# Optimization experiments

Hardware: AMD Instinct MI355X
Metric: run time of the kernel (lower is better)

## Reference

```python
"""Two layers of a hybrid bidirectional encoder trunk applied to two request groups with shared weights.

Inputs:
  x_prompt (BATCH, SEQ, D_MODEL), x_sample (DEC_BATCH, DEC_SEQ, D_MODEL)
  per-layer weights stacked on a leading DEPTH axis.
Outputs:
  (y_prompt (BATCH, SEQ, D_MODEL), y_sample (DEC_BATCH, DEC_SEQ, D_MODEL))

Each layer: x + RMSNorm_post(W_o( sum_b sigmoid(m_b) * P_b(branch_b * silu(g_b)) )), where all
branch inputs, SiLU gates and merge gates come from ONE projection of RMSNorm_pre(x):
  A: 2-D neighbourhood attention on a (ROWS x GRID_W) token grid, window min(8,ROWS) x 16, clamped
     at borders, learned per-head 2-D relative position bias.
  B: FNet mixing: real part of the 2-D DFT over (positions, group channels) per channel group.
  C: Conformer convolution module: GLU -> centred depthwise conv (width 31) -> LayerNorm -> swish,
     with its final pointwise projection being the branch projection P_C.
"""
import jax, jax.numpy as jnp
from jax import lax
import numpy as np

D_MODEL = 1024
BATCH = 32
SEQ = 2048
DEPTH = 2
DEC_BATCH = 4
DEC_SEQ = 8192

GRID_W = 64
WIN_R = 8
WIN_C = 16
NA_HEADS = 8
NA_HEAD_DIM = 64
NA_WIDTH = NA_HEADS * NA_HEAD_DIM
FT_GROUPS = 4
FT_GROUP_DIM = 64
FT_WIDTH = FT_GROUPS * FT_GROUP_DIM
CV_WIDTH = 256
CV_KERNEL = 31
NORM_EPS = 1e-6
NEG_INF = -1e30
SPLIT_SIZES = (NA_WIDTH, NA_WIDTH, NA_WIDTH, NA_WIDTH,
               FT_WIDTH, FT_WIDTH,
               CV_WIDTH, CV_WIDTH, CV_WIDTH,
               D_MODEL, D_MODEL, D_MODEL)
D_IN = sum(SPLIT_SIZES)


def rms_norm(x, g):
    x32 = x.astype(jnp.float32)
    y = x32 * lax.rsqrt(jnp.mean(x32 * x32, axis=-1, keepdims=True) + NORM_EPS)
    return (y * g.astype(jnp.float32)).astype(x.dtype)


def layer_norm(x, g, b):
    x32 = x.astype(jnp.float32)
    mu = jnp.mean(x32, axis=-1, keepdims=True)
    xc = x32 - mu
    var = jnp.mean(xc * xc, axis=-1, keepdims=True)
    y = xc * lax.rsqrt(var + NORM_EPS) * g.astype(jnp.float32) + b.astype(jnp.float32)
    return y.astype(x.dtype)


def neighbourhood_attention(q, k, v, rel_pos_bias):
    b, l = q.shape[0], q.shape[1]
    rows = l // GRID_W
    wr = min(WIN_R, rows)
    qg = q.reshape(b, rows, GRID_W, NA_HEADS, NA_HEAD_DIM) * (NA_HEAD_DIM ** -0.5)
    kg = k.reshape(b, rows, GRID_W, NA_HEADS, NA_HEAD_DIM)
    vg = v.reshape(b, rows, GRID_W, NA_HEADS, NA_HEAD_DIM)
    col = jnp.arange(GRID_W)
    c_start = jnp.clip(col - WIN_C // 2, 0, GRID_W - WIN_C)
    col_valid = (col[None, :] >= c_start[:, None]) & (col[None, :] < c_start[:, None] + WIN_C)
    dc_idx = jnp.clip(col[None, :] - col[:, None] + WIN_C - 1, 0, 2 * WIN_C - 2)
    bias_c = rel_pos_bias[:, :, dc_idx]

    def row_block(r):
        r_start = jnp.clip(r - wr // 2, 0, rows - wr)
        k_blk = lax.dynamic_slice_in_dim(kg, r_start, wr, axis=1)
        v_blk = lax.dynamic_slice_in_dim(vg, r_start, wr, axis=1)
        q_row = lax.dynamic_index_in_dim(qg, r, axis=1, keepdims=False)
        dr_idx = r_start + jnp.arange(wr) - r + WIN_R - 1
        bias = jnp.take(bias_c, dr_idx, axis=1).transpose(0, 2, 1, 3)
        s = jnp.einsum('bqhd,bikhd->bhqik', q_row, k_blk).astype(jnp.float32)
        s = s + bias[None].astype(jnp.float32)
        s = jnp.where(col_valid[None, None, :, None, :], s, NEG_INF)
        p = jax.nn.softmax(s.reshape(b, NA_HEADS, GRID_W, wr * GRID_W), axis=-1)
        p = p.reshape(b, NA_HEADS, GRID_W, wr, GRID_W).astype(v.dtype)
        return jnp.einsum('bhqik,bikhd->bqhd', p, v_blk)

    out = lax.map(row_block, jnp.arange(rows))
    return out.transpose(1, 0, 2, 3, 4).reshape(b, l, NA_WIDTH)


def fourier_mix(u):
    b, l, _ = u.shape
    ug = u.reshape(b, l, FT_GROUPS, FT_GROUP_DIM).astype(jnp.float32)
    f = jnp.fft.fft2(ug, axes=(1, 3), norm="ortho").real
    return f.reshape(b, l, FT_WIDTH).astype(u.dtype)


def conformer_conv(u_val, u_glu_gate, dw_w, dw_b, ln_g, ln_b):
    h = u_val * jax.nn.sigmoid(u_glu_gate)
    h = lax.conv_general_dilated(
        h, dw_w.astype(h.dtype)[:, None, :], window_strides=(1,),
        padding=[(CV_KERNEL // 2, CV_KERNEL // 2)],
        dimension_numbers=('NWC', 'WIO', 'NWC'), feature_group_count=CV_WIDTH) + dw_b
    return jax.nn.silu(layer_norm(h, ln_g, ln_b))


def encoder_layer(x, pre_g, post_g, w_in, rpb, dw_w, dw_b, cn_g, cn_b, w_a, w_b, w_c, w_o):
    b, l, _ = x.shape
    h = rms_norm(x, pre_g)
    z = h @ w_in
    split_pts = np.cumsum(SPLIT_SIZES)[:-1].tolist()
    (q, k, v, gate_a, u_b, gate_b, c_val, c_glu, gate_c,
     merge_a, merge_b, merge_c) = jnp.split(z, split_pts, axis=-1)
    heads = lambda t: t.reshape(b, l, NA_HEADS, NA_HEAD_DIM)
    y_a = neighbourhood_attention(heads(q), heads(k), heads(v), rpb) * jax.nn.silu(gate_a)
    y_b = fourier_mix(u_b) * jax.nn.silu(gate_b)
    y_c = conformer_conv(c_val, c_glu, dw_w, dw_b, cn_g, cn_b) * jax.nn.silu(gate_c)
    merged = (jax.nn.sigmoid(merge_a) * (y_a @ w_a)
              + jax.nn.sigmoid(merge_b) * (y_b @ w_b)
              + jax.nn.sigmoid(merge_c) * (y_c @ w_c))
    return x + rms_norm(merged @ w_o, post_g)


def setup_inputs(seed: int = 0) -> dict:
    key = jax.random.key(seed)
    ks = jax.random.split(key, 16)
    f32 = jnp.float32
    nrm = lambda k, shape, scale: (jax.random.normal(k, shape, f32) * scale).astype(f32)
    return {
        "x_prompt": nrm(ks[0], (BATCH, SEQ, D_MODEL), 1.0),
        "x_sample": nrm(ks[1], (DEC_BATCH, DEC_SEQ, D_MODEL), 1.0),
        "pre_norm_g": 1.0 + nrm(ks[2], (DEPTH, D_MODEL), 0.05),
        "post_norm_g": 1.0 + nrm(ks[3], (DEPTH, D_MODEL), 0.05),
        "w_in": nrm(ks[4], (DEPTH, D_MODEL, D_IN), D_MODEL ** -0.5),
        "rel_pos_bias": nrm(ks[5], (DEPTH, NA_HEADS, 2 * WIN_R - 1, 2 * WIN_C - 1), 0.5),
        "c_dw_w": nrm(ks[6], (DEPTH, CV_KERNEL, CV_WIDTH), CV_KERNEL ** -0.5),
        "c_dw_b": nrm(ks[7], (DEPTH, CV_WIDTH), 0.02),
        "c_norm_g": 1.0 + nrm(ks[8], (DEPTH, CV_WIDTH), 0.05),
        "c_norm_b": nrm(ks[9], (DEPTH, CV_WIDTH), 0.02),
        "w_a_out": nrm(ks[10], (DEPTH, NA_WIDTH, D_MODEL), NA_WIDTH ** -0.5),
        "w_b_out": nrm(ks[11], (DEPTH, FT_WIDTH, D_MODEL), FT_WIDTH ** -0.5),
        "w_c_out": nrm(ks[12], (DEPTH, CV_WIDTH, D_MODEL), CV_WIDTH ** -0.5),
        "w_o": nrm(ks[13], (DEPTH, D_MODEL, D_MODEL), D_MODEL ** -0.5),
    }


def reference(x_prompt, x_sample, pre_norm_g, post_norm_g, w_in, rel_pos_bias, c_dw_w, c_dw_b,
              c_norm_g, c_norm_b, w_a_out, w_b_out, w_c_out, w_o):
    y_prompt = x_prompt
    y_sample = x_sample
    for i in range(DEPTH):
        params = (pre_norm_g[i], post_norm_g[i], w_in[i], rel_pos_bias[i], c_dw_w[i], c_dw_b[i],
                  c_norm_g[i], c_norm_b[i], w_a_out[i], w_b_out[i], w_c_out[i], w_o[i])
        y_prompt = encoder_layer(y_prompt, *params)
        y_sample = encoder_layer(y_sample, *params)
    return (y_prompt, y_sample)
```

## Files before the change

### kernel.hip

```cpp
#include <hip/hip_runtime.h>
#include <hip/hip_cooperative_groups.h>
#include <cstdio>
#include <cstdint>
namespace cg = cooperative_groups;

#ifndef MK_ONE_LAUNCH
#define MK_ONE_LAUNCH 1
#endif

#ifndef PH_MASK
#define PH_MASK 0xFFFF
#endif
#define PHON(k) (((PH_MASK) >> (k)) & 1)
#define LAS __attribute__((address_space(3)))
typedef unsigned short bf16_t;
typedef short bf16x8 __attribute__((ext_vector_type(8)));
typedef short s16x4 __attribute__((ext_vector_type(4)));
typedef float f32x4 __attribute__((ext_vector_type(4)));
typedef unsigned u32x4 __attribute__((ext_vector_type(4)));
typedef unsigned u32x2 __attribute__((ext_vector_type(2)));

constexpr int DM = 1024;
constexpr int MP = 65536;
constexpr int MTOK = 98304;
constexpr int DIN = 6400;
constexpr int NG1 = 2560;
constexpr int ZMW = 1536;
constexpr int NYQ = 49152;
constexpr float EPS = 1e-6f;

constexpr size_t MiB = 1u << 20;
constexpr size_t WS_WIN = 0;
constexpr size_t WS_WG = 10 * MiB;
constexpr size_t WS_WM = 14 * MiB;
constexpr size_t WS_WA = 26 * MiB;
constexpr size_t WS_WB = 28 * MiB;
constexpr size_t WS_WC = 29 * MiB;
constexpr size_t WS_WO = 30 * MiB;
constexpr size_t WS_T = 34 * MiB;
constexpr size_t WS_RS = 35 * MiB;
constexpr size_t WS_SS = 35 * MiB + 512 * 1024;
constexpr size_t WS_XB = 36 * MiB;
constexpr size_t WS_ZM = 228 * MiB;
constexpr size_t WS_ZT = 516 * MiB;
constexpr size_t WS_YQ = 708 * MiB;
constexpr size_t WS_Y = 804 * MiB;
constexpr size_t WS_END = 996 * MiB;

constexpr int NWAVES = 8;
constexpr int LDS_BYTES = 147456;

__device__ __forceinline__ unsigned f2bf(float f) { unsigned u = __builtin_bit_cast(unsigned, f); return (u + 0x7fffu + ((u >> 16) & 1u)) >> 16; }
__device__ __forceinline__ unsigned pk2(float lo, float hi) { unsigned r; asm("v_cvt_pk_bf16_f32 %0, %1, %2" : "=v"(r) : "v"(lo), "v"(hi)); return r; }
__device__ __forceinline__ float bf2f(unsigned b) { return __builtin_bit_cast(float, b << 16); }
__device__ __forceinline__ float bflo(unsigned w) { return __builtin_bit_cast(float, w << 16); }
__device__ __forceinline__ float bfhi(unsigned w) { return __builtin_bit_cast(float, w & 0xffff0000u); }
__device__ __forceinline__ float sigmoidf_(float x) { return __builtin_amdgcn_rcpf(1.0f + __expf(-x)); }
__device__ __forceinline__ float siluf_(float x) { return x * __builtin_amdgcn_rcpf(1.0f + __expf(-x)); }
__device__ __forceinline__ float wave_sum(float v) {
#pragma unroll
    for (int o = 1; o < 64; o <<= 1) v += __shfl_xor(v, o);
    return v;
}
#define LDS_WAIT() asm volatile("s_waitcnt lgkmcnt(0)" ::: "memory")
#define GAS __attribute__((address_space(1)))

namespace pg8 {
constexpr int BM = 256, BK = 64, HALF = 128, HTB = HALF * BK * 2, STAGE_BYTES = 8 * HTB, NXCD = 8, WGM = 8;
__device__ __forceinline__ int lds_byte(int r, int c) { const int st = (r >> 4) * 2 + (c >> 5), rr = r & 15, cc = c & 31, ob = rr * 64 + cc * 2; return st * 1024 + (ob ^ (((ob >> 9) & 1) << 5)); }
__device__ __forceinline__ void stage_rc(int b, int& R, int& C) { const int st = b / 1024, sb = b % 1024, swz = sb ^ (((sb >> 9) & 1) << 5); R = (st >> 1) * 16 + swz / 64; C = (st & 1) * 32 + (swz % 64) / 2; }

__device__ __forceinline__ int perm32(int rho) { const int n = rho >> 4, i = rho & 15; return 8 * (i >> 2) + 4 * n + (i & 3); }
struct Unit { int pm, pn; };
struct Gemm { const bf16_t* A; const bf16_t* Bt; int M, N, K, lda, ldb; };

struct StaticOrder {
    int nM, nN, nwg, G, c;
    __device__ __forceinline__ void init(int M, int N, int G_, int c_) { nM = M / BM; nN = N / BM; nwg = nM * nN; G = G_; c = c_; }
    __device__ __forceinline__ bool next(int i, Unit& u) const {
        const long L = (long)i * G + c; if (L >= nwg) return false;
        int wgid = (int)L; { const int q = nwg / NXCD, r = nwg % NXCD, xcd = wgid % NXCD, off = wgid / NXCD; wgid = (xcd < r ? xcd * (q + 1) : r * (q + 1) + (xcd - r) * q) + off; }
        const int nig = WGM * nN, gid = wgid / nig, fm = gid * WGM, gsz = (nM - fm) < WGM ? (nM - fm) : WGM;
        u.pm = fm + ((wgid % nig) % gsz); u.pn = (wgid % nig) / gsz; return true;
    }
};

struct SingleUnit { Unit u; __device__ bool next(int i, Unit& o) const { if (i) return false; o = u; return true; } };
template <class Epi, class Sched, bool ALIGN_EPI>
__device__ __forceinline__ void gemm_phase(LAS unsigned char* lds, const Gemm g, const Sched& S, const Epi& E) {
    int tid = threadIdx.x; asm volatile("" : "+v"(tid));
    const int wid = __builtin_amdgcn_readfirstlane(tid >> 6), lane = tid & 63, wr = wid >> 2, wc = wid & 3, fr = lane & 15, fq = lane >> 4;
    const int K = g.K, nt = K / BK;
    unsigned voffA[2], voffB[2];
#pragma unroll
    for (int i = 0; i < 2; ++i) { int R, C; stage_rc(tid * 16 + i * 8192, R, C);
        const int Rb = (R & ~31) + perm32(R & 31);
        voffA[i] = (unsigned)(R * g.lda + C) * 2u; voffB[i] = (unsigned)(Rb * g.ldb + C) * 2u; }
    const size_t kstep = (size_t)(BK * 2);
    const size_t hstepA = (size_t)HALF * g.lda * 2, hstepB = (size_t)HALF * g.ldb * 2;
    const size_t tstepA = 2 * hstepA, tstepB = 2 * hstepB;
    const unsigned ldsw = (unsigned)wid * 1024u;
    const int aoff = lds_byte(wr * 64 + fr, fq * 8), boff = lds_byte(wc * 32 + fr, fq * 8);
#define PG8_SA(b, h) (((b) * 2 + (h)) * HTB)
#define PG8_SB(b, h) ((4 + (b) * 2 + (h)) * HTB)
#define PG8_STAGE(bufoff, gbase, voff) do { _Pragma("unroll") for (int _i = 0; _i < 2; ++_i) \
        __builtin_amdgcn_global_load_lds((const unsigned*)((const char*)(gbase) + (voff)[_i]), (LAS unsigned*)(lds + (bufoff) + ldsw + _i * 8192), 16, 0, 0); } while (0)
#define PG8_LDA(dst, b, h) do { _Pragma("unroll") for (int m = 0; m < 4; ++m) _Pragma("unroll") for (int k = 0; k < 2; ++k) dst[m][k] = *(const LAS bf16x8*)(lds + PG8_SA(b, h) + aoff + m * 2048 + k * 1024); } while (0)
#define PG8_LDB(dst, b, h) do { _Pragma("unroll") for (int n = 0; n < 2; ++n) _Pragma("unroll") for (int k = 0; k < 2; ++k) dst[n][k] = *(const LAS bf16x8*)(lds + PG8_SB(b, h) + boff + n * 2048 + k * 1024); } while (0)
#define PG8_MMA(ai, bj, At, Bt) do { __builtin_amdgcn_s_setprio(1); _Pragma("unroll") for (int m = 0; m < 4; ++m) _Pragma("unroll") for (int n = 0; n < 2; ++n) _Pragma("unroll") for (int k = 0; k < 2; ++k) \
        acc[ai][bj][m][n] = __builtin_amdgcn_mfma_f32_16x16x32_bf16(Bt[n][k], At[m][k], acc[ai][bj][m][n], 0, 0, 0); __builtin_amdgcn_s_setprio(0); } while (0)
#define PG8_WAIT_V(n) asm volatile("s_waitcnt vmcnt(" #n ")" ::: "memory")
#define PG8_WAIT_L(n) asm volatile("s_waitcnt lgkmcnt(" #n ")" ::: "memory")
#define PG8_BAR __builtin_amdgcn_s_barrier()
#define PG8_SCHED __builtin_amdgcn_sched_barrier(0)
    Unit cur, nxt; int ui = 0;
    if (!S.next(0, cur)) return;
    f32x4 acc[2][2][4][2];
#pragma unroll
    for (int a = 0; a < 2; ++a)
#pragma unroll
        for (int b = 0; b < 2; ++b)
#pragma unroll
            for (int m = 0; m < 4; ++m)
#pragma unroll
                for (int n = 0; n < 2; ++n) acc[a][b][m][n] = (f32x4){0.f, 0.f, 0.f, 0.f};
    bf16x8 At[4][2], B0[2][2], B1[2][2];
    const char* cA = (const char*)g.A + (size_t)cur.pm * tstepA; const char* cB = (const char*)g.Bt + (size_t)cur.pn * tstepB;
    PG8_STAGE(PG8_SB(0, 0), cB, voffB); PG8_STAGE(PG8_SB(0, 1), cB + hstepB, voffB); PG8_STAGE(PG8_SA(0, 0), cA, voffA); PG8_STAGE(PG8_SA(0, 1), cA + hstepA, voffA);
    if (wr == 1) PG8_BAR;
    PG8_WAIT_V(2); PG8_BAR;
    PG8_STAGE(PG8_SB(1, 0), cB + kstep, voffB); PG8_STAGE(PG8_SA(1, 0), cA + kstep, voffA); PG8_STAGE(PG8_SB(1, 1), cB + hstepB + kstep, voffB);
    PG8_WAIT_V(6); PG8_BAR;
    for (;;) {
// ... 219 lines not shown
    const float* rs; bf16_t* PT; bf16_t* MT; bf16_t* MG;
    __device__ __forceinline__ void operator()(const f32x4 (&acc)[2][2][4][2], const UnitX& u, int wr, int wc, int fr_, int fq_) const {
        int fr = fr_, fq = fq_; asm volatile("" : "+v"(fr), "+v"(fq));
        if ((u.seg & 1) == 0) {
            EPI_ROWS_BEGIN
            EPI_COLS8_BEGIN
                u32x4 w; w.x = pk2(v0[0], v0[1]); w.y = pk2(v0[2], v0[3]); w.z = pk2(v1[0], v1[1]); w.w = pk2(v1[2], v1[3]);
                *(GAS u32x4*)(PT + (size_t)(row - u.pm * BM) * 256 + col) = w;
            EPI_END
        } else {
            const int mode = u.seg >> 1;
            GAS bf16_t* dst = (mode == 2) ? (GAS bf16_t*)MG + (size_t)u.pm * BM * DM + u.pn * BM : (GAS bf16_t*)MT;
            const int dld = (mode == 2) ? DM : 256;
            const int rl0 = wr * 64 + fr, c0 = wc * 32 + 8 * fq;
#pragma unroll
            for (int ai = 0; ai < 2; ++ai) {
                u32x4 pv[4][2], mv[4][2];
#pragma unroll
                for (int m = 0; m < 4; ++m)
#pragma unroll
                    for (int bj = 0; bj < 2; ++bj) pv[m][bj] = *(const GAS u32x4*)(PT + (size_t)(ai * HALF + rl0 + m * 16) * 256 + bj * HALF + c0);
                if (mode != 0) {
#pragma unroll
                    for (int m = 0; m < 4; ++m)
#pragma unroll
                        for (int bj = 0; bj < 2; ++bj) mv[m][bj] = *(const GAS u32x4*)(MT + (size_t)(ai * HALF + rl0 + m * 16) * 256 + bj * HALF + c0);
                } else {
#pragma unroll
                    for (int m = 0; m < 4; ++m)
#pragma unroll
                        for (int bj = 0; bj < 2; ++bj) mv[m][bj] = (u32x4){0u, 0u, 0u, 0u};
                }
                __builtin_amdgcn_sched_barrier(0);
#pragma unroll
                for (int m = 0; m < 4; ++m)
#pragma unroll
                    for (int bj = 0; bj < 2; ++bj) {
                        const f32x4 v0 = acc[ai][bj][m][0], v1 = acc[ai][bj][m][1]; const u32x4 p = pv[m][bj], q = mv[m][bj];
                        const float r0 = bflo(q.x) + bflo(p.x) * sigmoidf_(v0[0]), r1 = bfhi(q.x) + bfhi(p.x) * sigmoidf_(v0[1]), r2 = bflo(q.y) + bflo(p.y) * sigmoidf_(v0[2]), r3 = bfhi(q.y) + bfhi(p.y) * sigmoidf_(v0[3]);
                        const float r4 = bflo(q.z) + bflo(p.z) * sigmoidf_(v1[0]), r5 = bfhi(q.z) + bfhi(p.z) * sigmoidf_(v1[1]), r6 = bflo(q.w) + bflo(p.w) * sigmoidf_(v1[2]), r7 = bfhi(q.w) + bfhi(p.w) * sigmoidf_(v1[3]);
                        u32x4 w; w.x = pk2(r0, r1); w.y = pk2(r2, r3); w.z = pk2(r4, r5); w.w = pk2(r6, r7);
                        *(GAS u32x4*)(dst + (size_t)(ai * HALF + rl0 + m * 16) * dld + bj * HALF + c0) = w;
                    }
                __builtin_amdgcn_sched_barrier(0);
            }
        }
    }
};
struct EpiG5 {
    bf16_t* O; float* ss;
    __device__ __forceinline__ void operator()(const f32x4 (&acc)[2][2][4][2], const Unit& u, int wr, int wc, int fr, int fq) const {
        EPI_ROWS_BEGIN float q = 0.f;
        EPI_COLS8_BEGIN
            u32x4 w; w.x = pk2(v0[0], v0[1]); w.y = pk2(v0[2], v0[3]); w.z = pk2(v1[0], v1[1]); w.w = pk2(v1[2], v1[3]);
            *(GAS u32x4*)((GAS bf16_t*)O + (size_t)row * DM + u.pn * BM + col) = w;
            q += ((v0[0] * v0[0] + v0[1] * v0[1]) + (v0[2] * v0[2] + v0[3] * v0[3])) + ((v1[0] * v1[0] + v1[1] * v1[1]) + (v1[2] * v1[2] + v1[3] * v1[3]));
        }
            q += __shfl_xor(q, 16); q += __shfl_xor(q, 32);
            if (fq == 0) atomicAdd(ss + row, q);
        }
    }
};
}

__device__ __forceinline__ void transpose_item(const float* W, int K, int pitch, int c0, int ncols, bf16_t* WT, int row_off, const float* g, float scale, LAS float* scr, int item, int lane) {
    const int nblk = ncols / 32, kb = item / nblk, nb = item % nblk, k0 = 64 * kb, n0 = 32 * nb;
#pragma unroll 8
    for (int i = 0; i < 32; ++i) { const int kk = 2 * i + (lane >> 5); float w = W[(size_t)(k0 + kk) * pitch + c0 + n0 + (lane & 31)] * scale; if (g) w *= g[k0 + kk]; scr[kk * 33 + (lane & 31)] = w; }
    LDS_WAIT(); asm volatile("" ::: "memory");
    const int c = lane & 7;
#pragma unroll
    for (int j = 0; j < 4; ++j) { const int n = (lane >> 3) + 8 * j; const LAS float* s = scr + (8 * c) * 33 + n;
        u32x4 o; o.x = pk2(s[0 * 33], s[1 * 33]); o.y = pk2(s[2 * 33], s[3 * 33]); o.z = pk2(s[4 * 33], s[5 * 33]); o.w = pk2(s[6 * 33], s[7 * 33]);
        *(u32x4*)(WT + (size_t)(row_off + n0 + n) * K + k0 + 8 * c) = o; }
    LDS_WAIT(); asm volatile("" ::: "memory");
}

struct Args { const float* in[14]; float* out; unsigned char* ws; int ph_lo, ph_hi; };

__device__ __forceinline__ void grid_row_info(int gr, int& seqbase, int& r, int& nrows) {
    if (gr < 1024) { seqbase = (gr >> 5) << 11; r = gr & 31; nrows = 32; } else { const int g2 = gr - 1024; seqbase = MP + ((g2 >> 7) << 13); r = g2 & 127; nrows = 128; }
}

constexpr int AT_KSLOT = 9216, AT_VSLOT = 8704, AT_VOFF = 73728, AT_BOFF = 143360;
__device__ __forceinline__ void attn_fill_issue(const GAS bf16_t* ZM, const GAS bf16_t* ZT, int tok0, int head, int tid, u32x4& kreg, u32x4& vreg) {
    kreg = *(const GAS u32x4*)(ZM + (size_t)(tok0 + (tid >> 3)) * ZMW + 512 + head * 64 + (tid & 7) * 8);
    vreg = *(const GAS u32x4*)(ZT + ((size_t)(tok0 >> 6) * 512 + head * 64) * 64 + tid * 8);
}
__device__ __forceinline__ void attn_fill_write(LAS unsigned char* lds, int slot, int tid, const u32x4 kreg, const u32x4 vreg) {
    *(LAS u32x4*)(lds + slot * AT_KSLOT + (tid >> 3) * 144 + (tid & 7) * 16) = kreg;
    LAS u32x2* vp = (LAS u32x2*)(lds + AT_VOFF + slot * AT_VSLOT + (tid >> 3) * 136 + (tid & 7) * 16);
    u32x2 a; a.x = vreg.x; a.y = vreg.y; u32x2 b; b.x = vreg.z; b.y = vreg.w;
    vp[0] = a; vp[1] = b;
}
__device__ __forceinline__ void attn_row_lds(LAS unsigned char* lds, int seqbase, int r, int rs, int head, int lane, int wave, const bf16x8 bq0, const bf16x8 bq1, GAS bf16_t* Y, const unsigned (&bcp)[32]) {
    const int g = wave & 3, dh = wave >> 2;
    const int qi = lane & 15, h4 = lane >> 4;
    const int cs = (g == 0) ? 0 : (g == 1) ? 8 : (g == 2) ? 24 : 32;
    const int qc = 16 * g + qi;
    const int qtok = seqbase + r * 64 + qc;
    f32x4 S[16];
    float mx = -3.0e38f;
#pragma unroll
    for (int hb = 0; hb < 2; ++hb) {
        bf16x8 ak[8][2];
#pragma unroll
        for (int tt = 0; tt < 8; ++tt) {
            const int t = hb * 8 + tt, kr = t >> 1, hf = t & 1;
            const int slot = (rs + kr) & 7;
            const LAS unsigned char* kp = lds + slot * AT_KSLOT + (cs + 16 * hf + qi) * 144 + h4 * 16;
            ak[tt][0] = *(const LAS bf16x8*)kp; ak[tt][1] = *(const LAS bf16x8*)(kp + 64);
        }
        __builtin_amdgcn_sched_barrier(0);
#pragma unroll
        for (int tt = 0; tt < 8; ++tt) {
            const int t = hb * 8 + tt;
            f32x4 s = {0.f, 0.f, 0.f, 0.f};
            s = __builtin_amdgcn_mfma_f32_16x16x32_bf16(ak[tt][0], bq0, s, 0, 0, 0);
            s = __builtin_amdgcn_mfma_f32_16x16x32_bf16(ak[tt][1], bq1, s, 0, 0, 0);
            s[0] += bflo(bcp[2 * t]); s[1] += bfhi(bcp[2 * t]); s[2] += bflo(bcp[2 * t + 1]); s[3] += bfhi(bcp[2 * t + 1]);
            mx = fmaxf(mx, fmaxf(fmaxf(s[0], s[1]), fmaxf(s[2], s[3])));
            S[t] = s;
        }
        __builtin_amdgcn_sched_barrier(0);
    }
    u32x2 vf[2][8][2];
#pragma unroll
    for (int dti = 0; dti < 2; ++dti)
#pragma unroll
        for (int kr = 0; kr < 8; ++kr) {
            const int slot = (rs + kr) & 7;
            const LAS unsigned char* vp = lds + AT_VOFF + slot * AT_VSLOT + ((2 * dh + dti) * 16 + qi) * 136 + (cs + 4 * h4) * 2;
            vf[dti][kr][0] = *(const LAS u32x2*)vp; vf[dti][kr][1] = *(const LAS u32x2*)(vp + 32);
        }
    __builtin_amdgcn_sched_barrier(0);
    mx = fmaxf(mx, __shfl_xor(mx, 16)); mx = fmaxf(mx, __shfl_xor(mx, 32));
    float sum = 0.f;
    bf16x8 pf[8];
#pragma unroll
    for (int kr = 0; kr < 8; ++kr) {
        const f32x4 a = S[kr * 2], b = S[kr * 2 + 1];
        const float p0 = __expf(a[0] - mx), p1 = __expf(a[1] - mx), p2 = __expf(a[2] - mx), p3 = __expf(a[3] - mx);
        const float p4 = __expf(b[0] - mx), p5 = __expf(b[1] - mx), p6 = __expf(b[2] - mx), p7 = __expf(b[3] - mx);
        sum += ((p0 + p1) + (p2 + p3)) + ((p4 + p5) + (p6 + p7));
        u32x4 w; w.x = pk2(p0, p1); w.y = pk2(p2, p3); w.z = pk2(p4, p5); w.w = pk2(p6, p7);
        pf[kr] = __builtin_bit_cast(bf16x8, w);
    }
    sum += __shfl_xor(sum, 16); sum += __shfl_xor(sum, 32);
    const float inv = __builtin_amdgcn_rcpf(sum);
    GAS bf16_t* yp = Y + (size_t)qtok * DM + head * 64 + 4 * h4;
#pragma unroll
    for (int dti = 0; dti < 2; ++dti) {
        const int dt = 2 * dh + dti;
        f32x4 o = {0.f, 0.f, 0.f, 0.f};
#pragma unroll
        for (int kr = 0; kr < 8; ++kr) {
            u32x4 w; w.x = vf[dti][kr][0].x; w.y = vf[dti][kr][0].y; w.z = vf[dti][kr][1].x; w.w = vf[dti][kr][1].y;
            o = __builtin_amdgcn_mfma_f32_16x16x32_bf16(__builtin_bit_cast(bf16x8, w), pf[kr], o, 0, 0, 0);
        }
        u32x2 w; w.x = pk2(o[0] * inv, o[1] * inv); w.y = pk2(o[2] * inv, o[3] * inv);
        *(GAS u32x2*)(yp + dt * 16) = w;
    }
}
__device__ __forceinline__ void attn_unit(LAS unsigned char* lds, int seqbase, int nrows, int ra, int rb, int head, int tid, int lane, int wave,
                                          const bf16_t* ZM_, const bf16_t* ZT_, bf16_t* Y_, const float* rpb) {
    const GAS bf16_t* ZM = (const GAS bf16_t*)ZM_; const GAS bf16_t* ZT = (const GAS bf16_t*)ZT_; GAS bf16_t* Y = (GAS bf16_t*)Y_;
    int rs = ra - 4; rs = rs < 0 ? 0 : rs; rs = rs > nrows - 8 ? nrows - 8 : rs;
    {   u32x4 kreg[8], vreg[8];
#pragma unroll
        for (int k = 0; k < 8; ++k) attn_fill_issue(ZM, ZT, seqbase + (rs + k) * 64, head, tid, kreg[k], vreg[k]);
        LAS float* bw = (LAS float*)(lds + AT_BOFF);
        if (tid < 465) bw[tid] = rpb[head * 465 + tid];
#pragma unroll
        for (int k = 0; k < 8; ++k) attn_fill_write(lds, (rs + k) & 7, tid, kreg[k], vreg[k]);
    }
    const GAS bf16_t* qbase = ZM + (size_t)(seqbase + 16 * (wave & 3) + (lane & 15)) * ZMW + head * 64 + 8 * (lane >> 4);
    bf16x8 q0 = *(const GAS bf16x8*)(qbase + (size_t)ra * 64 * ZMW), q1 = *(const GAS bf16x8*)(qbase + (size_t)ra * 64 * ZMW + 32);
    __syncthreads();
    unsigned bcp[32]; int cdelta = 1000;
#pragma unroll
    for (int i = 0; i < 32; ++i) bcp[i] = 0u;
#pragma unroll 1
    for (int r = ra; r < rb; ++r) {
        if (rs - r != cdelta) {
            cdelta = rs - r;
            const LAS float* bias = (const LAS float*)(lds + AT_BOFF);
            const int g_ = wave & 3, qi_ = lane & 15, h4_ = lane >> 4, cs_ = (g_ == 0) ? 0 : (g_ == 1) ? 8 : (g_ == 2) ? 24 : 32, qc_ = 16 * g_ + qi_;
            int cst_ = qc_ - 8; cst_ = cst_ < 0 ? 0 : cst_; cst_ = cst_ > 48 ? 48 : cst_;
#pragma unroll
            for (int t = 0; t < 16; ++t) {
                float bv[4];
#pragma unroll
                for (int e = 0; e < 4; ++e) {
                    const int kc = cs_ + 16 * (t & 1) + 4 * h4_ + e; int dc = kc - qc_ + 15; dc = dc < 0 ? 0 : dc; dc = dc > 30 ? 30 : dc;
                    const float b = bias[(cdelta + (t >> 1) + 7) * 31 + dc];
                    bv[e] = ((kc >= cst_) && (kc < cst_ + 16)) ? b : -1.0e30f;
                }
                bcp[2 * t] = pk2(bv[0], bv[1]); bcp[2 * t + 1] = pk2(bv[2], bv[3]);
            }
        }
        const int rq = (r + 1 < rb) ? r + 1 : r;
        const bf16x8 nq0 = *(const GAS bf16x8*)(qbase + (size_t)rq * 64 * ZMW), nq1 = *(const GAS bf16x8*)(qbase + (size_t)rq * 64 * ZMW + 32);
        int rsn = r + 1 - 4; rsn = rsn < 0 ? 0 : rsn; rsn = rsn > nrows - 8 ? nrows - 8 : rsn;
        const bool adv = (r + 1 < rb) && (rsn != rs);
        u32x4 kreg = {0u, 0u, 0u, 0u}, vreg = {0u, 0u, 0u, 0u};
        if (adv) attn_fill_issue(ZM, ZT, seqbase + (rsn + 7) * 64, head, tid, kreg, vreg);
        attn_row_lds(lds, seqbase, r, rs, head, lane, wave, q0, q1, Y, bcp);
        LDS_WAIT(); __builtin_amdgcn_s_barrier(); asm volatile("" ::: "memory");
        if (adv) attn_fill_write(lds, (rsn + 7) & 7, tid, kreg, vreg);
        LDS_WAIT(); __builtin_amdgcn_s_barrier(); asm volatile("" ::: "memory");
        rs = rsn; q0 = nq0; q1 = nq1;
    }
}

#define DFT4(r0, i0, r1, i1, r2, i2, r3, i3) do { \
    const float ar_ = r0 + r2, ai_ = i0 + i2, br_ = r0 - r2, bi_ = i0 - i2, cr_ = r1 + r3, ci_ = i1 + i3, dr_ = r1 - r3, di_ = i1 - i3; \
    r0 = ar_ + cr_; i0 = ai_ + ci_; r1 = br_ + di_; i1 = bi_ - dr_; r2 = ar_ - cr_; i2 = ai_ - ci_; r3 = br_ - di_; i3 = bi_ + dr_; } while (0)
template <int R, int NU>
__device__ __forceinline__ void butterfly_unit(int tok0, int rowbase  , int p0, int t, const bf16_t* ZT_, bf16_t* YQ_, const float (&twr)[2][R], const float (&twi)[2][R]) {
    const GAS unsigned* zre = (const GAS unsigned*)((const GAS bf16_t*)ZT_ + (size_t)MTOK * 512 + ((size_t)(tok0 >> 9) * 512 + p0) * 512) + t;
    const GAS unsigned* zim = zre + 256 * 256;
    float xr[NU][2][R], xi[NU][2][R];
#pragma unroll
    for (int u = 0; u < NU; ++u)
#pragma unroll
        for (int s = 0; s < R; ++s) {
            const unsigned wr_ = zre[(size_t)s * 512 * 256 + u * 256], wi_ = zim[(size_t)s * 512 * 256 + u * 256];
            xr[u][0][s] = bflo(wr_); xr[u][1][s] = bfhi(wr_); xi[u][0][s] = bflo(wi_); xi[u][1][s] = bfhi(wi_);
        }
#pragma unroll
    for (int u = 0; u < NU; ++u) {
#pragma unroll
        for (int h = 0; h < 2; ++h) {
            if constexpr (R == 4) {
                DFT4(xr[u][h][0], xi[u][h][0], xr[u][h][1], xi[u][h][1], xr[u][h][2], xi[u][h][2], xr[u][h][3], xi[u][h][3]);
            } else {
#pragma unroll
                for (int b = 0; b < 4; ++b) DFT4(xr[u][h][b], xi[u][h][b], xr[u][h][4 + b], xi[u][h][4 + b], xr[u][h][8 + b], xi[u][h][8 + b], xr[u][h][12 + b], xi[u][h][12 + b]);
                constexpr float WR[10] = {1.f, 0.9238795325f, 0.7071067812f, 0.3826834324f, 0.f, 0.f, -0.7071067812f, 0.f, 0.f, -0.9238795325f};
                constexpr float WI[10] = {0.f, -0.3826834324f, -0.7071067812f, -0.9238795325f, -1.f, 0.f, -0.7071067812f, 0.f, 0.f, 0.3826834324f};
#pragma unroll
                for (int c = 1; c < 4; ++c)
#pragma unroll
                    for (int b = 1; b < 4; ++b) { const float w0 = WR[c * b], w1 = WI[c * b]; const float tr = xr[u][h][4 * c + b] * w0 - xi[u][h][4 * c + b] * w1, ti = xr[u][h][4 * c + b] * w1 + xi[u][h][4 * c + b] * w0; xr[u][h][4 * c + b] = tr; xi[u][h][4 * c + b] = ti; }
#pragma unroll
                for (int c = 0; c < 4; ++c) DFT4(xr[u][h][4 * c], xi[u][h][4 * c], xr[u][h][4 * c + 1], xi[u][h][4 * c + 1], xr[u][h][4 * c + 2], xi[u][h][4 * c + 2], xr[u][h][4 * c + 3], xi[u][h][4 * c + 3]);
            }
        }
        GAS unsigned* d0 = (GAS unsigned*)((GAS bf16_t*)YQ_ + (size_t)(rowbase + u) * 1024) + t;
#pragma unroll
        for (int q = 0; q < R; ++q) {
            const int sl = (R == 16) ? 4 * (q & 3) + (q >> 2) : q;
            const float r0 = xr[u][0][sl] * twr[0][q] - xi[u][0][sl] * twi[0][q], i0 = xr[u][0][sl] * twi[0][q] + xi[u][0][sl] * twr[0][q];
            const float r1 = xr[u][1][sl] * twr[1][q] - xi[u][1][sl] * twi[1][q], i1 = xr[u][1][sl] * twi[1][q] + xi[u][1][sl] * twr[1][q];
            GAS unsigned* d = d0 + (size_t)q * 256 * 512;
            d[0] = pk2(r0, r1); d[256] = pk2(i0, i1);
        }
    }
}

template <int MODE>
__device__ __forceinline__ void row_pass(int gw, int NGW, int lane, const float* x_prompt, const float* x_sample, float* out, bf16_t* XB, const bf16_t* O, float* RS, float* SS, const float* gpost) {
    for (int m = gw; m < MTOK; m += NGW) {
        f32x4 v[4];
        GAS u32x2* xbrow = (GAS u32x2*)((GAS bf16_t*)XB + (size_t)m * DM) + lane;
        if constexpr (MODE == 2) {
            u32x2 xv[4];
#pragma unroll
            for (int j = 0; j < 4; ++j) xv[j] = xbrow[64 * j];
            const float irs = RS[m];
#pragma unroll
            for (int j = 0; j < 4; ++j) { v[j][0] = bflo(xv[j].x) * irs; v[j][1] = bfhi(xv[j].x) * irs; v[j][2] = bflo(xv[j].y) * irs; v[j][3] = bfhi(xv[j].y) * irs; }
        } else {
            const GAS f32x4* xr = (const GAS f32x4*)((m < MP) ? x_prompt + (size_t)m * DM : x_sample + (size_t)(m - MP) * DM) + lane;
#pragma unroll
            for (int j = 0; j < 4; ++j) v[j] = xr[64 * j];
        }
        if constexpr (MODE != 0) {
            const float rq = rsqrtf(SS[m] * (1.0f / DM) + EPS);
            const GAS u32x2* orow = (const GAS u32x2*)((const GAS bf16_t*)O + (size_t)m * DM) + lane;
#pragma unroll
            for (int j = 0; j < 4; ++j) { const u32x2 ov = orow[64 * j]; const f32x4 gp = *((const GAS f32x4*)gpost + lane + 64 * j);
                v[j][0] += bflo(ov.x) * rq * gp[0]; v[j][1] += bfhi(ov.x) * rq * gp[1]; v[j][2] += bflo(ov.y) * rq * gp[2]; v[j][3] += bfhi(ov.y) * rq * gp[3]; }
            if constexpr (MODE == 2) {
                GAS f32x4* orow2 = (GAS f32x4*)(out + (size_t)m * DM) + lane;
#pragma unroll
                for (int j = 0; j < 4; ++j) orow2[64 * j] = v[j];
            }
        }
        if constexpr (MODE != 2) {
            float s = 0.f;
#pragma unroll
            for (int j = 0; j < 4; ++j) s += (v[j][0] * v[j][0] + v[j][1] * v[j][1]) + (v[j][2] * v[j][2] + v[j][3] * v[j][3]);
            s = wave_sum(s);
// ... 226 lines not shown
```

Before: 5.763 ms.

## Process two attention rows per iteration with a 9-slot K/V ring

The neighbourhood-attention unit now has the two halves of the workgroup (wave>>2) handle adjacent query rows concurrently, instead of splitting the head dimension of a single row. The LDS ring grows from 8 to 9 row slots so both rows' 8-row windows fit, and each iteration streams in up to two new K/V rows. This halves the number of loop iterations and barrier pairs per unit, and each wave now computes all four 16-wide output dim tiles. In exchange it uses more LDS, adds modulo-9 slot arithmetic, and increases per-wave PV MFMA and LDS-read work.

New measurement: 5.599 ms. -2.9%, faster.

```diff
diff --git a/kernel.hip b/kernel.hip
--- a/kernel.hip
+++ b/kernel.hip
@@ -48,7 +48,7 @@
 constexpr size_t WS_END = 996 * MiB;
 
 constexpr int NWAVES = 8;
-constexpr int LDS_BYTES = 147456;
+constexpr int LDS_BYTES = 163840;
 
 __device__ __forceinline__ unsigned f2bf(float f) { unsigned u = __builtin_bit_cast(unsigned, f); return (u + 0x7fffu + ((u >> 16) & 1u)) >> 16; }
 __device__ __forceinline__ unsigned pk2(float lo, float hi) { unsigned r; asm("v_cvt_pk_bf16_f32 %0, %1, %2" : "=v"(r) : "v"(lo), "v"(hi)); return r; }
@@ -434,7 +434,8 @@
     if (gr < 1024) { seqbase = (gr >> 5) << 11; r = gr & 31; nrows = 32; } else { const int g2 = gr - 1024; seqbase = MP + ((g2 >> 7) << 13); r = g2 & 127; nrows = 128; }
 }
 
-constexpr int AT_KSLOT = 9216, AT_VSLOT = 8704, AT_VOFF = 73728, AT_BOFF = 143360;
+constexpr int AT_NSLOT = 9, AT_KSLOT = 9216, AT_VSLOT = 8704, AT_VOFF = AT_NSLOT * AT_KSLOT, AT_BOFF = AT_VOFF + AT_NSLOT * AT_VSLOT;
+static_assert(AT_BOFF + 465 * 4 <= LDS_BYTES, "attention LDS map");
 __device__ __forceinline__ void attn_fill_issue(const GAS bf16_t* ZM, const GAS bf16_t* ZT, int tok0, int head, int tid, u32x4& kreg, u32x4& vreg) {
     kreg = *(const GAS u32x4*)(ZM + (size_t)(tok0 + (tid >> 3)) * ZMW + 512 + head * 64 + (tid & 7) * 8);
     vreg = *(const GAS u32x4*)(ZT + ((size_t)(tok0 >> 6) * 512 + head * 64) * 64 + tid * 8);
@@ -446,11 +447,12 @@
     vp[0] = a; vp[1] = b;
 }
 __device__ __forceinline__ void attn_row_lds(LAS unsigned char* lds, int seqbase, int r, int rs, int head, int lane, int wave, const bf16x8 bq0, const bf16x8 bq1, GAS bf16_t* Y, const unsigned (&bcp)[32]) {
-    const int g = wave & 3, dh = wave >> 2;
+    const int g = wave & 3;
     const int qi = lane & 15, h4 = lane >> 4;
     const int cs = (g == 0) ? 0 : (g == 1) ? 8 : (g == 2) ? 24 : 32;
     const int qc = 16 * g + qi;
     const int qtok = seqbase + r * 64 + qc;
+    const int sb = rs % AT_NSLOT;
     f32x4 S[16];
     float mx = -3.0e38f;
 #pragma unroll
@@ -459,7 +461,7 @@
 #pragma unroll
         for (int tt = 0; tt < 8; ++tt) {
             const int t = hb * 8 + tt, kr = t >> 1, hf = t & 1;
-            const int slot = (rs + kr) & 7;
+            int slot = sb + kr; slot = slot >= AT_NSLOT ? slot - AT_NSLOT : slot;
             const LAS unsigned char* kp = lds + slot * AT_KSLOT + (cs + 16 * hf + qi) * 144 + h4 * 16;
             ak[tt][0] = *(const LAS bf16x8*)kp; ak[tt][1] = *(const LAS bf16x8*)(kp + 64);
         }
@@ -476,16 +478,6 @@
         }
         __builtin_amdgcn_sched_barrier(0);
     }
-    u32x2 vf[2][8][2];
-#pragma unroll
-    for (int dti = 0; dti < 2; ++dti)
-#pragma unroll
-        for (int kr = 0; kr < 8; ++kr) {
-            const int slot = (rs + kr) & 7;
-            const LAS unsigned char* vp = lds + AT_VOFF + slot * AT_VSLOT + ((2 * dh + dti) * 16 + qi) * 136 + (cs + 4 * h4) * 2;
-            vf[dti][kr][0] = *(const LAS u32x2*)vp; vf[dti][kr][1] = *(const LAS u32x2*)(vp + 32);
-        }
-    __builtin_amdgcn_sched_barrier(0);
     mx = fmaxf(mx, __shfl_xor(mx, 16)); mx = fmaxf(mx, __shfl_xor(mx, 32));
     float sum = 0.f;
     bf16x8 pf[8];
@@ -502,40 +494,57 @@
     const float inv = __builtin_amdgcn_rcpf(sum);
     GAS bf16_t* yp = Y + (size_t)qtok * DM + head * 64 + 4 * h4;
 #pragma unroll
-    for (int dti = 0; dti < 2; ++dti) {
-        const int dt = 2 * dh + dti;
-        f32x4 o = {0.f, 0.f, 0.f, 0.f};
-#pragma unroll
-        for (int kr = 0; kr < 8; ++kr) {
-            u32x4 w; w.x = vf[dti][kr][0].x; w.y = vf[dti][kr][0].y; w.z = vf[dti][kr][1].x; w.w = vf[dti][kr][1].y;
-            o = __builtin_amdgcn_mfma_f32_16x16x32_bf16(__builtin_bit_cast(bf16x8, w), pf[kr], o, 0, 0, 0);
-        }
-        u32x2 w; w.x = pk2(o[0] * inv, o[1] * inv); w.y = pk2(o[2] * inv, o[3] * inv);
-        *(GAS u32x2*)(yp + dt * 16) = w;
-    }
-}
+    for (int dp = 0; dp < 2; ++dp) {
+        u32x2 vf[2][8][2];
+#pragma unroll
+        for (int dti = 0; dti < 2; ++dti)
+#pragma unroll
+            for (int kr = 0; kr < 8; ++kr) {
+                int slot = sb + kr; slot = slot >= AT_NSLOT ? slot - AT_NSLOT : slot;
+                const LAS unsigned char* vp = lds + AT_VOFF + slot * AT_VSLOT + ((2 * dp + dti) * 16 + qi) * 136 + (cs + 4 * h4) * 2;
+                vf[dti][kr][0] = *(const LAS u32x2*)vp; vf[dti][kr][1] = *(const LAS u32x2*)(vp + 32);
+            }
+        __builtin_amdgcn_sched_barrier(0);
+#pragma unroll
+        for (int dti = 0; dti < 2; ++dti) {
+            f32x4 o = {0.f, 0.f, 0.f, 0.f};
+#pragma unroll
+            for (int kr = 0; kr < 8; ++kr) {
+                u32x4 w; w.x = vf[dti][kr][0].x; w.y = vf[dti][kr][0].y; w.z = vf[dti][kr][1].x; w.w = vf[dti][kr][1].y;
+                o = __builtin_amdgcn_mfma_f32_16x16x32_bf16(__builtin_bit_cast(bf16x8, w), pf[kr], o, 0, 0, 0);
+            }
+            u32x2 w; w.x = pk2(o[0] * inv, o[1] * inv); w.y = pk2(o[2] * inv, o[3] * inv);
+            *(GAS u32x2*)(yp + (2 * dp + dti) * 16) = w;
+        }
+        __builtin_amdgcn_sched_barrier(0);
+    }
+}
+#define ATT_RS(r_) ((r_) - 4 < 0 ? 0 : ((r_) - 4 > nrows - 8 ? nrows - 8 : (r_) - 4))
 __device__ __forceinline__ void attn_unit(LAS unsigned char* lds, int seqbase, int nrows, int ra, int rb, int head, int tid, int lane, int wave,
                                           const bf16_t* ZM_, const bf16_t* ZT_, bf16_t* Y_, const float* rpb) {
     const GAS bf16_t* ZM = (const GAS bf16_t*)ZM_; const GAS bf16_t* ZT = (const GAS bf16_t*)ZT_; GAS bf16_t* Y = (GAS bf16_t*)Y_;
-    int rs = ra - 4; rs = rs < 0 ? 0 : rs; rs = rs > nrows - 8 ? nrows - 8 : rs;
-    {   u32x4 kreg[8], vreg[8];
-#pragma unroll
-        for (int k = 0; k < 8; ++k) attn_fill_issue(ZM, ZT, seqbase + (rs + k) * 64, head, tid, kreg[k], vreg[k]);
+    const int rsel = wave >> 2;
+    const int lo = ATT_RS(ra);
+    int top = lo + 8;
+    {   u32x4 kreg[9], vreg[9];
+#pragma unroll
+        for (int k = 0; k < 9; ++k) { int row = lo + k; row = row > nrows - 1 ? nrows - 1 : row; attn_fill_issue(ZM, ZT, seqbase + row * 64, head, tid, kreg[k], vreg[k]); }
         LAS float* bw = (LAS float*)(lds + AT_BOFF);
         if (tid < 465) bw[tid] = rpb[head * 465 + tid];
 #pragma unroll
-        for (int k = 0; k < 8; ++k) attn_fill_write(lds, (rs + k) & 7, tid, kreg[k], vreg[k]);
+        for (int k = 0; k < 9; ++k) attn_fill_write(lds, (lo + k) % AT_NSLOT, tid, kreg[k], vreg[k]);
     }
     const GAS bf16_t* qbase = ZM + (size_t)(seqbase + 16 * (wave & 3) + (lane & 15)) * ZMW + head * 64 + 8 * (lane >> 4);
-    bf16x8 q0 = *(const GAS bf16x8*)(qbase + (size_t)ra * 64 * ZMW), q1 = *(const GAS bf16x8*)(qbase + (size_t)ra * 64 * ZMW + 32);
+    bf16x8 q0 = *(const GAS bf16x8*)(qbase + (size_t)(ra + rsel) * 64 * ZMW), q1 = *(const GAS bf16x8*)(qbase + (size_t)(ra + rsel) * 64 * ZMW + 32);
     __syncthreads();
     unsigned bcp[32]; int cdelta = 1000;
 #pragma unroll
     for (int i = 0; i < 32; ++i) bcp[i] = 0u;
 #pragma unroll 1
-    for (int r = ra; r < rb; ++r) {
-        if (rs - r != cdelta) {
-            cdelta = rs - r;
+    for (int r = ra; r < rb; r += 2) {
+        const int rr = r + rsel, rs = ATT_RS(rr);
+        if (rs - rr != cdelta) {
+            cdelta = rs - rr;
             const LAS float* bias = (const LAS float*)(lds + AT_BOFF);
             const int g_ = wave & 3, qi_ = lane & 15, h4_ = lane >> 4, cs_ = (g_ == 0) ? 0 : (g_ == 1) ? 8 : (g_ == 2) ? 24 : 32, qc_ = 16 * g_ + qi_;
             int cst_ = qc_ - 8; cst_ = cst_ < 0 ? 0 : cst_; cst_ = cst_ > 48 ? 48 : cst_;
@@ -551,17 +560,19 @@
                 bcp[2 * t] = pk2(bv[0], bv[1]); bcp[2 * t + 1] = pk2(bv[2], bv[3]);
             }
         }
-        const int rq = (r + 1 < rb) ? r + 1 : r;
-        const bf16x8 nq0 = *(const GAS bf16x8*)(qbase + (size_t)rq * 64 * ZMW), nq1 = *(const GAS bf16x8*)(qbase + (size_t)rq * 64 * ZMW + 32);
-        int rsn = r + 1 - 4; rsn = rsn < 0 ? 0 : rsn; rsn = rsn > nrows - 8 ? nrows - 8 : rsn;
-        const bool adv = (r + 1 < rb) && (rsn != rs);
-        u32x4 kreg = {0u, 0u, 0u, 0u}, vreg = {0u, 0u, 0u, 0u};
-        if (adv) attn_fill_issue(ZM, ZT, seqbase + (rsn + 7) * 64, head, tid, kreg, vreg);
-        attn_row_lds(lds, seqbase, r, rs, head, lane, wave, q0, q1, Y, bcp);
+        const int rqn = (r + 2 < rb) ? rr + 2 : rr;
+        const bf16x8 nq0 = *(const GAS bf16x8*)(qbase + (size_t)rqn * 64 * ZMW), nq1 = *(const GAS bf16x8*)(qbase + (size_t)rqn * 64 * ZMW + 32);
+        int ntop = (r + 2 < rb) ? ATT_RS(r + 3) + 7 : top; ntop = ntop < top ? top : ntop;
+        const int nnew = ntop - top;
+        u32x4 kreg0 = {0u, 0u, 0u, 0u}, vreg0 = {0u, 0u, 0u, 0u}, kreg1 = {0u, 0u, 0u, 0u}, vreg1 = {0u, 0u, 0u, 0u};
+        if (nnew >= 1) attn_fill_issue(ZM, ZT, seqbase + (top + 1) * 64, head, tid, kreg0, vreg0);
+        if (nnew >= 2) attn_fill_issue(ZM, ZT, seqbase + (top + 2) * 64, head, tid, kreg1, vreg1);
+        attn_row_lds(lds, seqbase, rr, rs, head, lane, wave, q0, q1, Y, bcp);
         LDS_WAIT(); __builtin_amdgcn_s_barrier(); asm volatile("" ::: "memory");
-        if (adv) attn_fill_write(lds, (rsn + 7) & 7, tid, kreg, vreg);
+        if (nnew >= 1) attn_fill_write(lds, (top + 1) % AT_NSLOT, tid, kreg0, vreg0);
+        if (nnew >= 2) attn_fill_write(lds, (top + 2) % AT_NSLOT, tid, kreg1, vreg1);
         LDS_WAIT(); __builtin_amdgcn_s_barrier(); asm volatile("" ::: "memory");
-        rs = rsn; q0 = nq0; q1 = nq1;
+        top = ntop; q0 = nq0; q1 = nq1;
     }
 }
 
```
